# Kernel tuning notes

Measured on AMD Instinct MI355X. Metric: run time of the kernel, lower is better.

## Reference

```python
"""Hybrid bidirectional encoder layer (Hymba-style parallel head groups) run on two request batches with shared weights.

Per layer:
  h   = RMSNorm(x)
  qkv = h @ w_in                      (one combined projection, columns split between two head groups)
  oA  = 2-D neighbourhood attention    (8 heads, min(8,ROWS) x 16 clamped grid window, learned 2-D relative bias)
  oB  = dilated sliding-window attention (8 heads, (window, dilation) = (128,1),(512,4),(2048,16),
        outputs of the three patterns merged with softmax-denominator weights, ALiBi distance penalty)
  x   = x + concat(RMSNorm_A(oA), RMSNorm_B(oB)) @ w_out
  x   = x + SwiGLU(RMSNorm(x))
Final RMSNorm.

Inputs:  x_prompt (BATCH, SEQ, D_MODEL), x_sample (DEC_BATCH, DEC_SEQ, D_MODEL), weights.
Outputs: (y_prompt (BATCH, SEQ, D_MODEL), y_sample (DEC_BATCH, DEC_SEQ, D_MODEL)).
"""
import jax, jax.numpy as jnp
from jax import lax
import numpy as np

D_MODEL = 1024
BATCH = 4
SEQ = 4096
DEPTH = 1
DEC_BATCH = 32
DEC_SEQ = 2048

HEAD_DIM = 64
N_HEADS = D_MODEL // HEAD_DIM
NA_HEADS = N_HEADS // 2
DIL_HEADS = N_HEADS - NA_HEADS
NA_WIDTH = NA_HEADS * HEAD_DIM
DIL_WIDTH = DIL_HEADS * HEAD_DIM
QKV_WIDTH = 3 * (NA_WIDTH + DIL_WIDTH)
D_FF = -(-8 * D_MODEL // (3 * 256)) * 256
GRID_W = 64
NA_ROWS = 8
NA_COLS = 16
NA_KEY_COLS = 2 * NA_COLS
DIL_PATTERNS = ((128, 1), (512, 4), (2048, 16))
RMS_EPS = 1e-6
NEG = -1e30


def rms_norm(x, g):
    xf = x.astype(jnp.float32)
    y = xf * lax.rsqrt(jnp.mean(xf * xf, axis=-1, keepdims=True) + RMS_EPS)
    return (y * g.astype(jnp.float32)).astype(x.dtype)


def alibi_slopes(n):
    return np.array([2.0 ** (-8.0 * (i + 1) / n) for i in range(n)], dtype=np.float32)


def neighbourhood_attention(q, k, v, rpb):
    b, t, h, dh = q.shape
    rows = t // GRID_W
    kh = min(NA_ROWS, rows)
    nblk = GRID_W // NA_COLS
    qcol = np.arange(GRID_W).reshape(nblk, NA_COLS)
    kstart = np.clip(np.arange(nblk) * NA_COLS - NA_COLS // 2, 0, GRID_W - NA_KEY_COLS)
    kcol = kstart[:, None] + np.arange(NA_KEY_COLS)
    wstart = np.clip(qcol - NA_COLS // 2, 0, GRID_W - NA_COLS)
    kc3 = kcol[:, None, :]
    col_ok = (kc3 >= wstart[..., None]) & (kc3 < wstart[..., None] + NA_COLS)
    rel_c_idx = np.clip(kc3 - qcol[..., None] + NA_COLS - 1, 0, 2 * NA_COLS - 2)
    col_bias = rpb.astype(jnp.float32)[:, :, rel_c_idx]
    mask = jnp.asarray(col_ok)[:, None, :, None, :]

    qg = (q * (dh ** -0.5)).reshape(b, rows, nblk, NA_COLS, h, dh).transpose(1, 0, 2, 3, 4, 5)
    kg = k.reshape(b, rows, GRID_W, h, dh)[:, :, kcol]
    vg = v.reshape(b, rows, GRID_W, h, dh)[:, :, kcol]

    def row_fn(args):
        r, q_r = args
        rs = jnp.clip(r - kh // 2, 0, rows - kh)
        k_r = lax.dynamic_slice_in_dim(kg, rs, kh, axis=1)
        v_r = lax.dynamic_slice_in_dim(vg, rs, kh, axis=1)
        roff = rs + jnp.arange(kh) - r + NA_ROWS - 1
        bias = col_bias[:, roff].transpose(2, 0, 3, 1, 4)
        s = jnp.einsum('bnqhd,bknjhd->bnhqkj', q_r, k_r).astype(jnp.float32)
        s = jnp.where(mask, s + bias, NEG)
        p = jax.nn.softmax(s, axis=(-2, -1))
        o = jnp.einsum('bnhqkj,bknjhd->bnqhd', p.astype(v.dtype), v_r)
        return o.reshape(b, GRID_W, h, dh)

    out = lax.map(row_fn, (jnp.arange(rows), qg))
    return out.transpose(1, 0, 2, 3, 4).reshape(b, t, h, dh)


def dilated_branch(q, k, v, slopes, window, dilation):
    b, t, h, dh = q.shape
    half = window // (2 * dilation)
    L = t // dilation
    c = half
    nb = -(-L // c)
    lp = nb * c

    def phase(x):
        return x.reshape(b, L, dilation, h, dh).transpose(0, 2, 1, 3, 4)

    def band(x):
        xp = jnp.pad(phase(x), ((0, 0), (0, 0), (c, lp - L + c), (0, 0), (0, 0)))
        xp = xp.reshape(b, dilation, nb + 2, c, h, dh)
        return jnp.concatenate([xp[:, :, :-2], xp[:, :, 1:-1], xp[:, :, 2:]], axis=3)

    qp = jnp.pad(phase(q * (dh ** -0.5)), ((0, 0), (0, 0), (0, lp - L), (0, 0), (0, 0)))
    qp = qp.reshape(b, dilation, nb, c, h, dh)
    kb, vb = band(k), band(v)
    diff = np.arange(3 * c)[None, :] - c - np.arange(c)[:, None]
    lk = np.arange(nb)[:, None] * c - c + np.arange(3 * c)[None, :]
    valid = (np.abs(diff)[None] <= half) & (lk[:, None, :] >= 0) & (lk[:, None, :] < L)
    bias = -slopes[:, None, None] * jnp.asarray((dilation * np.abs(diff)).astype(np.float32))
    s = jnp.einsum('bpnqhd,bpnkhd->bpnhqk', qp, kb).astype(jnp.float32)
    s = jnp.where(jnp.asarray(valid)[:, None], s + bias, NEG)
    m = s.max(-1)
    e = jnp.exp(s - m[..., None])
    den = e.sum(-1)
    num = jnp.einsum('bpnhqk,bpnkhd->bpnqhd', e, vb.astype(jnp.float32))

    def unphase(x):
        x = x.reshape((b, dilation, lp) + x.shape[4:])[:, :, :L]
        x = jnp.swapaxes(x, 1, 2)
        return x.reshape((b, t) + x.shape[3:])

    return (unphase(m.transpose(0, 1, 2, 4, 3)), unphase(num), unphase(den.transpose(0, 1, 2, 4, 3)))


def dilated_attention(q, k, v, slopes):
    branches = [dilated_branch(q, k, v, slopes, w, d) for (w, d) in DIL_PATTERNS]
    m_all = jnp.stack([br[0] for br in branches])
    wts = jnp.exp(m_all - m_all.max(0))
    num = sum(wts[i][..., None] * branches[i][1] for i in range(len(branches)))
    den = sum(wts[i] * branches[i][2] for i in range(len(branches)))
    return num / den[..., None]


def encoder_layer(x, w_in, rpb, g_attn, g_na, g_dil, w_out, g_ffn, w_gate, w_up, w_down):
    b, t, _ = x.shape
    hn = rms_norm(x, g_attn)
    proj = hn @ w_in
    qa, ka, va, qd, kd, vd = jnp.split(proj, 6, axis=-1)
    heads = lambda z: z.reshape(b, t, -1, HEAD_DIM)
    slopes = jnp.asarray(alibi_slopes(DIL_HEADS))
    oa = neighbourhood_attention(heads(qa), heads(ka), heads(va), rpb).reshape(b, t, NA_WIDTH)
    od = dilated_attention(heads(qd), heads(kd), heads(vd), slopes).astype(x.dtype).reshape(b, t, DIL_WIDTH)
    mix = jnp.concatenate([rms_norm(oa, g_na), rms_norm(od, g_dil)], axis=-1)
    x = x + mix @ w_out
    hn = rms_norm(x, g_ffn)
    return x + (jax.nn.silu(hn @ w_gate) * (hn @ w_up)) @ w_down


def setup_inputs(seed: int = 0) -> dict:
    key = jax.random.key(seed)
    ks = jax.random.split(key, 14)
    nrm = lambda k_, shp, sc: jax.random.normal(k_, shp, jnp.float32) * sc
    gain = lambda k_, n: 1.0 + 0.01 * jax.random.normal(k_, (DEPTH, n), jnp.float32)
    return {
        "x_prompt": jax.random.normal(ks[0], (BATCH, SEQ, D_MODEL), jnp.float32),
        "x_sample": jax.random.normal(ks[1], (DEC_BATCH, DEC_SEQ, D_MODEL), jnp.float32),
        "w_in": nrm(ks[2], (DEPTH, D_MODEL, QKV_WIDTH), D_MODEL ** -0.5),
        "rpb": nrm(ks[3], (DEPTH, NA_HEADS, 2 * NA_ROWS - 1, 2 * NA_COLS - 1), 0.02),
        "g_attn": gain(ks[4], D_MODEL),
        "g_na": gain(ks[5], NA_WIDTH),
        "g_dil": gain(ks[6], DIL_WIDTH),
        "w_out": nrm(ks[7], (DEPTH, D_MODEL, D_MODEL), D_MODEL ** -0.5),
        "g_ffn": gain(ks[8], D_MODEL),
        "w_gate": nrm(ks[9], (DEPTH, D_MODEL, D_FF), D_MODEL ** -0.5),
        "w_up": nrm(ks[10], (DEPTH, D_MODEL, D_FF), D_MODEL ** -0.5),
        "w_down": nrm(ks[11], (DEPTH, D_FF, D_MODEL), D_FF ** -0.5),
        "g_final": 1.0 + 0.01 * jax.random.normal(ks[12], (D_MODEL,), jnp.float32),
    }


def reference(x_prompt, x_sample, w_in, rpb, g_attn, g_na, g_dil, w_out, g_ffn, w_gate, w_up, w_down, g_final):
    def trunk(x):
        for l in range(DEPTH):
            x = encoder_layer(x, w_in[l], rpb[l], g_attn[l], g_na[l], g_dil[l], w_out[l],
                              g_ffn[l], w_gate[l], w_up[l], w_down[l])
        return rms_norm(x, g_final)

    y_prompt = trunk(x_prompt)
    y_sample = trunk(x_sample)
    return (y_prompt, y_sample)
```

## Files before the change

kernel.hip:

```cpp
#include <hip/hip_runtime.h>
#include <hip/hip_cooperative_groups.h>
#include <cstdio>
#include <cstdint>
namespace cg = cooperative_groups;
namespace pg8 {
#define PG8_LAS __attribute__((address_space(3)))
typedef unsigned short bf16_t;
typedef short bf16x8 __attribute__((ext_vector_type(8)));
typedef float f32x4 __attribute__((ext_vector_type(4)));
typedef unsigned u32x4 __attribute__((ext_vector_type(4)));
constexpr int BM = 256, BK = 64, HALF = 128, HTB = HALF * BK * 2  , STAGE_BYTES = 8 * HTB, NXCD = 8, WGM = 8;

__host__ __device__ __forceinline__ int lds_byte(int r, int c) { const int st = (r >> 4) * 2 + (c >> 5), rr = r & 15, cc = c & 31, ob = rr * 64 + cc * 2; return st * 1024 + (ob ^ (((ob >> 9) & 1) << 5)); }
__host__ __device__ __forceinline__ void stage_rc(int b, int& R, int& C) { const int st = b / 1024, sb = b % 1024, swz = sb ^ (((sb >> 9) & 1) << 5); R = (st >> 1) * 16 + swz / 64; C = (st & 1) * 32 + (swz % 64) / 2; }
__host__ __device__ __forceinline__ int perm32(int rho) { const int n = rho >> 4, i = rho & 15; return 8 * (i >> 2) + 4 * n + (i & 3); }

struct Unit { int pm, pn; };
struct Gemm { const bf16_t* A; const bf16_t* Bt; int M, N, K; };

struct StaticOrder {
    int nM, nN, nwg, G, c;
    __host__ __device__ void init(int M, int N, int G_, int c_) { nM = M / BM; nN = N / BM; nwg = nM * nN; G = G_; c = c_; }
    __host__ __device__ bool next(int i, Unit& u) const {
        const long L = (long)i * G + c; if (L >= nwg) return false;
        int wgid = (int)L; { const int q = nwg / NXCD, r = nwg % NXCD, xcd = wgid % NXCD, off = wgid / NXCD; wgid = (xcd < r ? xcd * (q + 1) : r * (q + 1) + (xcd - r) * q) + off; }
        const int nig = WGM * nN, gid = wgid / nig, fm = gid * WGM, gsz = (nM - fm) < WGM ? (nM - fm) : WGM;
        u.pm = fm + ((wgid % nig) % gsz); u.pn = (wgid % nig) / gsz; return true;
    }
    __device__ __forceinline__ void a_ready(const Unit&) const {}
    __device__ __forceinline__ void done(const Unit&) const {}
};


typedef float f32x2_t __attribute__((ext_vector_type(2))); typedef __bf16 bf16x2_t __attribute__((ext_vector_type(2)));
__device__ __forceinline__ unsigned cvt_pk_bf16(float lo, float hi) { const f32x2_t v = {lo, hi}; const bf16x2_t b = __builtin_convertvector(v, bf16x2_t); return __builtin_bit_cast(unsigned, b); }
typedef unsigned u32x2 __attribute__((ext_vector_type(2)));

struct EpiStoreBf16 {
    static constexpr bool PERM = true, AFTER_DRAIN = false;
    bf16_t* O; int ldc;
    __device__ __forceinline__ void operator()(const f32x4 (&acc)[2][2][4][2], const Unit& u, int wr, int wc, int fr, int fq) const {
        const int row0 = u.pm * BM + wr * 64 + fr, col0 = u.pn * BM + wc * 32 + 8 * fq;
#pragma unroll
        for (int ai = 0; ai < 2; ++ai)
#pragma unroll
            for (int m = 0; m < 4; ++m) { bf16_t* rowp = O + (size_t)(row0 + ai * HALF + m * 16) * ldc + col0;
#pragma unroll
                for (int bj = 0; bj < 2; ++bj) { const f32x4 v0 = acc[ai][bj][m][0], v1 = acc[ai][bj][m][1];
                    u32x4 w; w.x = cvt_pk_bf16(v0[0], v0[1]); w.y = cvt_pk_bf16(v0[2], v0[3]); w.z = cvt_pk_bf16(v1[0], v1[1]); w.w = cvt_pk_bf16(v1[2], v1[3]);
                    *(u32x4*)(rowp + bj * HALF) = w; } }
    }
};

template <bool FIRST> struct EpiResid {
    static constexpr bool PERM = false, AFTER_DRAIN = false;
    const float* srow; const float* ginv; int split; const bf16_t* rb; bf16_t* ob; float* ss;
    __device__ __forceinline__ void operator()(const f32x4 (&acc)[2][2][4][2], const Unit& u, int wr, int wc, int fr, int fq) const {
        const int row0 = u.pm * BM + wr * 64 + fr, col0 = u.pn * BM + wc * 32 + 4 * fq;
        f32x4 gi[2][2];
#pragma unroll
        for (int bj = 0; bj < 2; ++bj)
#pragma unroll
            for (int n = 0; n < 2; ++n) gi[bj][n] = FIRST ? *(const f32x4*)(ginv + col0 + bj * HALF + n * 16) : (f32x4){1.f, 1.f, 1.f, 1.f};
#pragma unroll
        for (int ai = 0; ai < 2; ++ai)
#pragma unroll
            for (int m = 0; m < 4; ++m) { const int row = row0 + ai * HALF + m * 16;
                const bf16_t* rbp = rb + (size_t)row * 1024 + col0;
                const float sr = FIRST ? srow[row] : 1.0f;
                bf16_t* op = ob + (size_t)row * 1024 + col0;
                float s = 0.f;
#pragma unroll
                for (int bj = 0; bj < 2; ++bj)
#pragma unroll
                    for (int n = 0; n < 2; ++n) { const int c = bj * HALF + n * 16; f32x4 r;
                        { const u32x2 w = *(const u32x2*)(rbp + c); r = (f32x4){__uint_as_float(w.x << 16), __uint_as_float(w.x & 0xffff0000u), __uint_as_float(w.y << 16), __uint_as_float(w.y & 0xffff0000u)}; }
                        if (FIRST) r = r * gi[bj][n] * sr;
                        const f32x4 v = r + acc[ai][bj][m][n];
                        u32x2 w; w.x = cvt_pk_bf16(v[0], v[1]); w.y = cvt_pk_bf16(v[2], v[3]); *(u32x2*)(op + c) = w;
                        s += (v[0] * v[0] + v[1] * v[1]) + (v[2] * v[2] + v[3] * v[3]); }
                s += __shfl_xor(s, 16); s += __shfl_xor(s, 32); if (fq == 0) ss[(size_t)row * 16 + u.pn * 4 + wc] = s; }
    }
};

struct EpiSwiglu {
    static constexpr bool PERM = true, AFTER_DRAIN = false;
    bf16_t* H; int ldh; const float* ss;
    __device__ __forceinline__ void operator()(const f32x4 (&acc)[2][2][4][2], const Unit& u, int wr, int wc, int fr, int fq) const {
        const int row0 = u.pm * BM + wr * 64 + fr, f0 = u.pn * HALF + wc * 32 + 8 * fq;
#pragma unroll
        for (int ai = 0; ai < 2; ++ai)
#pragma unroll
            for (int m = 0; m < 4; ++m) { const int row = row0 + ai * HALF + m * 16;
                const f32x4* sp = (const f32x4*)(ss + (size_t)row * 16); const f32x4 a = sp[0], b = sp[1], c = sp[2], d = sp[3];
                const float tot = ((a[0] + a[1]) + (a[2] + a[3])) + ((b[0] + b[1]) + (b[2] + b[3])) + ((c[0] + c[1]) + (c[2] + c[3])) + ((d[0] + d[1]) + (d[2] + d[3]));
                const float rinv = 1.0f / sqrtf(tot * (1.0f / 1024.0f) + 1e-6f);
                float hv[8];
#pragma unroll
                for (int n = 0; n < 2; ++n)
#pragma unroll
                    for (int i = 0; i < 4; ++i) { const float g = acc[ai][0][m][n][i] * rinv, up = acc[ai][1][m][n][i] * rinv;
                        const float e = __builtin_amdgcn_exp2f(g * -1.4426950408889634f); hv[n * 4 + i] = g * __builtin_amdgcn_rcpf(1.0f + e) * up; }
                u32x4 w; w.x = cvt_pk_bf16(hv[0], hv[1]); w.y = cvt_pk_bf16(hv[2], hv[3]); w.z = cvt_pk_bf16(hv[4], hv[5]); w.w = cvt_pk_bf16(hv[6], hv[7]);
                *(u32x4*)(H + (size_t)row * ldh + f0) = w; }
    }
};

template <class Epi, class Sched, bool ALIGN_EPI = false, bool SP2 = false>
__device__ __forceinline__ void gemm_phase(PG8_LAS unsigned char* lds, const Gemm g, const Sched& S, const Epi& E, const int wid_in) {
    int lane_ = __builtin_amdgcn_mbcnt_hi(~0u, __builtin_amdgcn_mbcnt_lo(~0u, 0u)); asm volatile("" : "+v"(lane_)); const int wid = wid_in, lane = lane_ & 63, tid = wid * 64 + lane, wr = wid >> 2, wc = wid & 3, fr = lane & 15, fq = lane >> 4;
    const int K = g.K, nt = K / BK;
    unsigned voffA[2], voffB[2];
#pragma unroll
    for (int i = 0; i < 2; ++i) { int R, C; stage_rc(tid * 16 + i * 8192, R, C); const int Rb = Epi::PERM ? ((R & ~31) + perm32(R & 31)) : R;
        voffA[i] = (unsigned)(R * K + C) * 2u; voffB[i] = (unsigned)(Rb * K + C) * 2u; }
    const size_t kstep = (size_t)(BK * 2);
    const size_t hstep = (size_t)HALF * K * 2;
    const size_t tstep = 2 * hstep;
    const unsigned ldsw = (unsigned)wid * 1024u;
    const int aoff = lds_byte(wr * 64 + fr, fq * 8), boff = lds_byte(wc * 32 + fr, fq * 8);
#define PG8_SA(b, h) (((b) * 2 + (h)) * HTB)
#define PG8_SB(b, h) ((4 + (b) * 2 + (h)) * HTB)
#define PG8_STAGE(bufoff, gbase, voff) do { _Pragma("unroll") for (int _i = 0; _i < 2; ++_i) \
        __builtin_amdgcn_global_load_lds((const unsigned*)((const char*)(gbase) + (voff)[_i]), (PG8_LAS unsigned*)(lds + (bufoff) + ldsw + _i * 8192), 16, 0, 0); } while (0)
#define PG8_LDA(dst, b, h) do { _Pragma("unroll") for (int m = 0; m < 4; ++m) _Pragma("unroll") for (int k = 0; k < 2; ++k) dst[m][k] = *(const PG8_LAS bf16x8*)(lds + PG8_SA(b, h) + aoff + m * 2048 + k * 1024); } while (0)
#define PG8_LDB(dst, b, h) do { _Pragma("unroll") for (int n = 0; n < 2; ++n) _Pragma("unroll") for (int k = 0; k < 2; ++k) dst[n][k] = *(const PG8_LAS bf16x8*)(lds + PG8_SB(b, h) + boff + n * 2048 + k * 1024); } while (0)
#define PG8_MMA(ai, bj, At, Bt) do { __builtin_amdgcn_s_setprio(1); _Pragma("unroll") for (int m = 0; m < 4; ++m) _Pragma("unroll") for (int n = 0; n < 2; ++n) _Pragma("unroll") for (int k = 0; k < 2; ++k) \
        acc[ai][bj][m][n] = __builtin_amdgcn_mfma_f32_16x16x32_bf16(Bt[n][k], At[m][k], acc[ai][bj][m][n], 0, 0, 0); __builtin_amdgcn_s_setprio(0); } while (0)
#define PG8_WAIT_V(n) asm volatile("s_waitcnt vmcnt(" #n ")" ::: "memory")
#define PG8_WAIT_L(n) asm volatile("s_waitcnt lgkmcnt(" #n ")" ::: "memory")
#define PG8_BAR __builtin_amdgcn_s_barrier()
#define PG8_SCHED __builtin_amdgcn_sched_barrier(0)
    Unit cur, nxt; int ui = 0;
    if (!S.next(0, cur)) return;
    f32x4 acc[2][2][4][2];
#pragma unroll
    for (int a = 0; a < 2; ++a)
#pragma unroll
        for (int b = 0; b < 2; ++b)
#pragma unroll
            for (int m = 0; m < 4; ++m)
#pragma unroll
                for (int n = 0; n < 2; ++n) acc[a][b][m][n] = (f32x4){0.f, 0.f, 0.f, 0.f};
    bf16x8 At[4][2], B0[2][2], B1[2][2];
    const char* cA = (const char*)g.A + (size_t)cur.pm * tstep; const char* cB = (const char*)g.Bt + (size_t)cur.pn * tstep;
    S.a_ready(cur);
    if constexpr (SP2) {
        PG8_STAGE(PG8_SB(0, 0), cB, voffB); PG8_STAGE(PG8_SB(0, 1), cB + hstep, voffB); PG8_STAGE(PG8_SA(0, 0), cA, voffA); PG8_STAGE(PG8_SA(0, 1), cA + hstep, voffA);
        if (wr == 1) PG8_BAR;
        PG8_WAIT_V(2); PG8_BAR;
        PG8_STAGE(PG8_SB(1, 0), cB + kstep, voffB); PG8_STAGE(PG8_SA(1, 0), cA + kstep, voffA); PG8_STAGE(PG8_SB(1, 1), cB + hstep + kstep, voffB);
        PG8_WAIT_V(6); PG8_BAR;
    } else {
        PG8_STAGE(PG8_SB(0, 0), cB, voffB); PG8_STAGE(PG8_SA(0, 0), cA, voffA); PG8_STAGE(PG8_SB(0, 1), cB + hstep, voffB); PG8_STAGE(PG8_SA(0, 1), cA + hstep, voffA);
        if (wr == 1) PG8_BAR;
        PG8_WAIT_V(4); PG8_BAR;
        PG8_STAGE(PG8_SB(1, 0), cB + kstep, voffB); PG8_STAGE(PG8_SA(1, 0), cA + kstep, voffA); PG8_STAGE(PG8_SB(1, 1), cB + hstep + kstep, voffB);
        PG8_WAIT_V(6); PG8_BAR;
    }
    for (;;) {
        const bool has_next = S.next(ui + 1, nxt);
        const char* nA = has_next ? (const char*)g.A + (size_t)nxt.pm * tstep : cA; const char* nB = has_next ? (const char*)g.Bt + (size_t)nxt.pn * tstep : cB;
        for (int t = 0; t < nt; t += 2) {
            const bool last = (t == nt - 2);
            const char* a1 = cA + (size_t)(t + 1) * kstep;
            const char* a2 = last ? nA : cA + (size_t)(t + 2) * kstep; const char* b2 = last ? nB : cB + (size_t)(t + 2) * kstep;
            const char* a3 = a2 + kstep; const char* b3 = b2 + kstep;
            if (last && has_next) S.a_ready(nxt);
            if constexpr (SP2) {
            PG8_LDB(B0, 0, 0); PG8_LDB(B1, 0, 1); PG8_SCHED; PG8_LDA(At, 0, 0); PG8_STAGE(PG8_SA(1, 1), a1 + hstep, voffA);
            PG8_WAIT_V(8); PG8_WAIT_L(0); PG8_BAR; PG8_MMA(0, 0, At, B0); PG8_MMA(0, 1, At, B1); PG8_BAR; PG8_SCHED;
            PG8_LDA(At, 0, 1); PG8_STAGE(PG8_SB(0, 0), b2, voffB); PG8_STAGE(PG8_SB(0, 1), b2 + hstep, voffB); PG8_STAGE(PG8_SA(0, 0), a2, voffA);
            PG8_WAIT_V(8); PG8_WAIT_L(0); PG8_BAR; PG8_MMA(1, 0, At, B0); PG8_MMA(1, 1, At, B1); PG8_BAR; PG8_SCHED;
            PG8_LDB(B0, 1, 0); PG8_LDB(B1, 1, 1); PG8_SCHED; PG8_LDA(At, 1, 0); PG8_STAGE(PG8_SA(0, 1), a2 + hstep, voffA);
            PG8_WAIT_V(8); PG8_WAIT_L(0); PG8_BAR; PG8_MMA(0, 0, At, B0); PG8_MMA(0, 1, At, B1); PG8_BAR; PG8_SCHED;
            PG8_LDA(At, 1, 1); PG8_STAGE(PG8_SB(1, 0), b3, voffB); PG8_STAGE(PG8_SB(1, 1), b3 + hstep, voffB); PG8_STAGE(PG8_SA(1, 0), a3, voffA);
            PG8_WAIT_V(8); PG8_WAIT_L(0); PG8_BAR; PG8_MMA(1, 0, At, B0); PG8_MMA(1, 1, At, B1); PG8_BAR; PG8_SCHED;
            } else {
            PG8_LDB(B0, 0, 0); PG8_SCHED; PG8_LDA(At, 0, 0); PG8_STAGE(PG8_SA(1, 1), a1 + hstep, voffA);
            PG8_WAIT_L(8); PG8_BAR; PG8_WAIT_L(0); PG8_MMA(0, 0, At, B0); PG8_BAR; PG8_SCHED;
            PG8_LDB(B1, 0, 1); PG8_STAGE(PG8_SB(0, 0), b2, voffB);
            PG8_BAR; PG8_WAIT_L(0); PG8_MMA(0, 1, At, B1); PG8_BAR;
            PG8_LDA(At, 0, 1); PG8_STAGE(PG8_SA(0, 0), a2, voffA);
            PG8_BAR; PG8_WAIT_L(0); PG8_MMA(1, 0, At, B0); PG8_BAR; PG8_SCHED;
            PG8_STAGE(PG8_SB(0, 1), b2 + hstep, voffB);
            PG8_WAIT_V(6); PG8_BAR; PG8_MMA(1, 1, At, B1); PG8_BAR;
            PG8_LDB(B0, 1, 0); PG8_SCHED; PG8_LDA(At, 1, 0); PG8_STAGE(PG8_SA(0, 1), a2 + hstep, voffA);
            PG8_WAIT_L(8); PG8_BAR; PG8_WAIT_L(0); PG8_MMA(0, 0, At, B0); PG8_BAR; PG8_SCHED;
            PG8_LDB(B1, 1, 1); PG8_STAGE(PG8_SB(1, 0), b3, voffB);
            PG8_BAR; PG8_WAIT_L(0); PG8_MMA(0, 1, At, B1); PG8_BAR;
            PG8_LDA(At, 1, 1); PG8_STAGE(PG8_SA(1, 0), a3, voffA);
            PG8_BAR; PG8_WAIT_L(0); PG8_MMA(1, 0, At, B0); PG8_BAR; PG8_SCHED;
            PG8_STAGE(PG8_SB(1, 1), b3 + hstep, voffB);
            PG8_WAIT_V(6); PG8_BAR; PG8_MMA(1, 1, At, B1); PG8_BAR;
            }
        }
        if constexpr (ALIGN_EPI) { if (wr == 0) PG8_BAR; }
        if constexpr (!Epi::AFTER_DRAIN) { E(acc, cur, wr, wc, fr, fq); S.done(cur); }
        if (!has_next) break;
#pragma unroll
        for (int a = 0; a < 2; ++a)
#pragma unroll
            for (int b = 0; b < 2; ++b)
#pragma unroll
                for (int m = 0; m < 4; ++m)
#pragma unroll
                    for (int n = 0; n < 2; ++n) acc[a][b][m][n] = (f32x4){0.f, 0.f, 0.f, 0.f};
        cur = nxt; cA = nA; cB = nB; ++ui;
        if constexpr (ALIGN_EPI) { if (wr == 1) PG8_BAR; }
    }
    PG8_WAIT_V(0);
    if constexpr (!ALIGN_EPI) { if (wr == 0) PG8_BAR; }
    PG8_BAR;
    if constexpr (Epi::AFTER_DRAIN) { E.fused(acc, cur, wr, wc, fr, fq, lds, wid, lane); S.done(cur); }
#undef PG8_SA
#undef PG8_SB
#undef PG8_STAGE
#undef PG8_LDA
#undef PG8_LDB
#undef PG8_MMA
#undef PG8_WAIT_V
#undef PG8_WAIT_L
#undef PG8_BAR
#undef PG8_SCHED
}
}

constexpr int DM = 1024, NPROMPT = 4 * 4096, NSAMPLE = 32 * 2048, MROWS = NPROMPT + NSAMPLE;
constexpr int QKVW = 3072, DFF = 2816, GUW = 2 * DFF;
constexpr float LOG2E = 1.4426950408889634f, RMS_EPS = 1e-6f;
constexpr size_t MiB = 1u << 20;
constexpr size_t WS_WIN = 2 * MiB, WS_WO = 8 * MiB, WS_WGU = 10 * MiB, WS_WD = 22 * MiB, WS_SS = 28 * MiB;
constexpr size_t WS_XN = 34 * MiB;
constexpr size_t WS_MIX = 194 * MiB;
constexpr size_t WS_QKV = 354 * MiB;
constexpr size_t WS_SROW = 1 * MiB, WS_GINV = 1 * MiB + 512 * 1024;
constexpr size_t WS_END = 834 * MiB;
constexpr int RING_BYTES = 131072, LDS_BYTES = 147456;

#define LAS __attribute__((address_space(3)))
typedef unsigned short bf16_t;
typedef short bf16x8 __attribute__((ext_vector_type(8)));
typedef short v4i16 __attribute__((ext_vector_type(4)));
typedef float f32x4 __attribute__((ext_vector_type(4)));
typedef unsigned u32x4 __attribute__((ext_vector_type(4)));
typedef unsigned u32x2 __attribute__((ext_vector_type(2)));

typedef float f32x2_t __attribute__((ext_vector_type(2))); typedef __bf16 bf16x2_t __attribute__((ext_vector_type(2)));
__device__ __forceinline__ unsigned cvtpk(float lo, float hi) { const f32x2_t v = {lo, hi}; const bf16x2_t b = __builtin_convertvector(v, bf16x2_t); return __builtin_bit_cast(unsigned, b); }
__device__ __forceinline__ float wave_sum(float v) {
#pragma unroll
    for (int o = 1; o < 64; o <<= 1) v += __shfl_xor(v, o);
    return v;
}

namespace att {
constexpr int VRS = 160, VBUF = 32 * VRS, KRS = 144, KBUF = 32 * KRS, WBUF = VBUF + KBUF;
constexpr int LDS_TAB = 8 * WBUF + 256, LDS_EXCH = 98304, LDS_GAIN = 106496;
constexpr float RESCALE_THR = 6.0f;
constexpr float M_INIT = -4096.f;
typedef float f32x2 __attribute__((ext_vector_type(2)));
struct Tile { f32x4 o[4]; float la; float m; };
__device__ __forceinline__ f32x4 mfma16(bf16x8 a, bf16x8 b, f32x4 c) { return __builtin_amdgcn_mfma_f32_16x16x32_bf16(a, b, c, 0, 0, 0); }
__device__ __forceinline__ v4i16 trd(LAS const unsigned char* p) { return __builtin_amdgcn_ds_read_tr16_b64_v4i16((LAS v4i16*)p); }
__device__ __forceinline__ void tile_init(Tile& t) {
#pragma unroll
    for (int dt = 0; dt < 4; ++dt) t.o[dt] = (f32x4){0.f, 0.f, 0.f, 0.f};
    t.la = 0.f; t.m = M_INIT;
}
__device__ __forceinline__ bf16x8 tile_softmax(Tile& t, float (&x)[8]) {
    float mx = fmaxf(fmaxf(fmaxf(x[0], x[1]), fmaxf(x[2], x[3])), fmaxf(fmaxf(x[4], x[5]), fmaxf(x[6], x[7])));
    { const auto r16 = __builtin_amdgcn_permlane16_swap(__float_as_uint(mx), __float_as_uint(mx), false, false); mx = fmaxf(__uint_as_float(r16[0]), __uint_as_float(r16[1])); }
    { const auto r32 = __builtin_amdgcn_permlane32_swap(__float_as_uint(mx), __float_as_uint(mx), false, false); mx = fmaxf(__uint_as_float(r32[0]), __uint_as_float(r32[1])); }
    if (__any(mx > RESCALE_THR)) {
        const float d = fmaxf(mx, 0.f), alpha = __builtin_amdgcn_exp2f(-d); t.m += d;
#pragma unroll
        for (int i = 0; i < 8; ++i) x[i] -= d;
#pragma unroll
        for (int dt = 0; dt < 4; ++dt) t.o[dt] = t.o[dt] * alpha;
        t.la = t.la * alpha;
    }
    float p[8];
#pragma unroll
    for (int i = 0; i < 8; ++i) p[i] = __builtin_amdgcn_exp2f(x[i]);
    t.la += ((p[0] + p[1]) + (p[2] + p[3])) + ((p[4] + p[5]) + (p[6] + p[7]));
    u32x4 pw; pw.x = cvtpk(p[0], p[1]); pw.y = cvtpk(p[2], p[3]); pw.z = cvtpk(p[4], p[5]); pw.w = cvtpk(p[6], p[7]);
    return __builtin_bit_cast(bf16x8, pw);
}
__device__ __forceinline__ void tile_pv(Tile& t, const bf16x8 pf, const bf16x8 (&vf)[4]) {
#pragma unroll
    for (int dt = 0; dt < 4; ++dt) t.o[dt] = mfma16(vf[dt], pf, t.o[dt]);
}
__device__ __forceinline__ void read_vfrags(bf16x8 (&vf)[4], LAS const unsigned char* vp) {
#pragma unroll
    for (int dt = 0; dt < 4; ++dt) { const v4i16 lo = trd(vp + dt * 32), hi = trd(vp + 16 * VRS + dt * 32);
        vf[dt] = (bf16x8){lo[0], lo[1], lo[2], lo[3], hi[0], hi[1], hi[2], hi[3]}; }
}
template <int SH, int NT, int QS, int CS, int NP> __device__ __forceinline__ void dil_run(Tile (&tl)[NT], const bf16x8 (&qf)[NT][2], const bf16_t* qkv_seq, int h, int T, int qb, float sld, LAS unsigned char* vbuf, int lane) {
    constexpr int D = 1 << SH;
    const int n = lane & 15, g = lane >> 4;
    const int lo_t = 64 - (qb >> SH), hi_t = 64 + ((T - 1 - qb) >> SH);
    float relb[NT], rlo[NT], rhi[NT];
#pragma unroll
    for (int c = 0; c < NT; ++c) { const int off = 64 + CS * c + QS * n; relb[c] = (float)(4 * g - off); rlo[c] = (float)max(-64, lo_t - off); rhi[c] = (float)min(64, hi_t - off); }
    const char* kvbase = (const char*)(qkv_seq + 2048 + h * 64 + (lane & 7) * 8);
    const int vrow = lane >> 3;
    LAS unsigned char* vw = vbuf + vrow * VRS + (lane & 7) * 16;
    LAS unsigned char* kw = vbuf + VBUF + vrow * KRS + (lane & 7) * 16;
    LAS const unsigned char* vp = vbuf + (4 * g + (n >> 2)) * VRS + (n & 3) * 8;
    LAS const unsigned char* kr = vbuf + VBUF + n * KRS + g * 16;
    u32x4 kA[4], vA[4];
#define DIL_LOAD(p, KN, VN) do { \
    _Pragma("unroll") for (int i = 0; i < 4; ++i) { const int tok = min(max(qb + D * (32 * (p) + vrow + 8 * i - 64), 0), T - 1); \
        const char* rp = kvbase + (unsigned)tok * (unsigned)(QKVW * 2); KN[i] = *(const u32x4*)rp; VN[i] = *(const u32x4*)(rp + 1024); } } while (0)
#define DIL_STEP(p, KN, VN) do { \
        _Pragma("unroll") for (int i = 0; i < 4; ++i) *(LAS u32x4*)(kw + 8 * i * KRS) = KN[i]; \
        bf16x8 kf[2][2]; \
        _Pragma("unroll") for (int tt = 0; tt < 2; ++tt) { kf[tt][0] = *(LAS const bf16x8*)(kr + tt * 16 * KRS); kf[tt][1] = *(LAS const bf16x8*)(kr + tt * 16 * KRS + 64); } \
        _Pragma("unroll") for (int i = 0; i < 4; ++i) *(LAS u32x4*)(vw + 8 * i * VRS) = VN[i]; \
// ... 114 lines not shown
    LAS float* tab = (LAS float*)(lds + LDS_TAB);
    { LAS float* gl = (LAS float*)(lds + LDS_GAIN); for (int i = tid; i < 1024; i += 512) gl[i] = (i < 512) ? g_dil[i] : g_na[i - 512]; }
    for (int i = tid; i < 8 * 16 * 32; i += 512) { const int c = i & 31, rr = (i >> 5) & 15, hh = i >> 9; tab[i] = (c < 31 && rr < 15) ? rpb[(hh * 15 + rr) * 31 + c] * LOG2E : -INFINITY; }
    __syncthreads();
    LAS unsigned char* vbuf = lds + h * WBUF;
    LAS float* exch = (LAS float*)(lds + LDS_EXCH);
    int par = 0;
    {
        const float sl2 = -LOG2E * __builtin_amdgcn_exp2f(-(float)(h + 1));
        for (int rep = 0; rep < REP_DIL; ++rep)
        for (int item = vcu; item < 1280; item += G) {
            const int jr = item / G, u0r = (item - jr * G) >> 2; const int unit = (G == 256) ? jr * 64 + (u0r & ~7) + ((u0r + jr) & 7) : (item >> 2); const int pg = item & 3;
            int sb, T, u0;
            if (unit < 64) { sb = (unit >> 4) * 4096; T = 4096; u0 = (unit & 15) * 256; } else { const int uu = unit - 64; sb = NPROMPT + (uu >> 3) * 2048; T = 2048; u0 = (uu & 7) * 256; }
            const bf16_t* qkv_seq = qkv + (size_t)sb * QKVW;
            const bf16_t* qcolp = qkv_seq + 1536 + h * 64 + 8 * g;
            {
                const int ub = u0 + pg; Tile tl[4]; bf16x8 qf[4][2];
#pragma unroll
                for (int c = 0; c < 4; ++c) { tile_init(tl[c]); load_q(qf[c], qcolp + (size_t)(ub + 4 * c + 16 * n) * QKVW); }
#pragma unroll
                for (int c = 0; c < 4; ++c) { Tile t1[1]; bf16x8 q1[1][2]; t1[0] = tl[c]; q1[0][0] = qf[c][0]; q1[0][1] = qf[c][1];
                    dil_run<4, 1, 1, 0, 5>(t1, q1, qkv_seq, h, T, ub + 4 * c, sl2 * 16.0f, vbuf, lane);
                    tl[c] = t1[0]; }
#pragma unroll
                for (int c = 0; c < 4; ++c) load_q(qf[c], qcolp + (size_t)(ub + 64 * c + 4 * n) * QKVW);
                regroup(tl, vbuf, lane);
                dil_run<2, 4, 1, 16, 6>(tl, qf, qkv_seq, h, T, ub, sl2 * 4.0f, vbuf, lane);
                dil_run<0, 4, 4, 64, 12>(tl, qf, qkv_seq, h, T, ub, sl2, vbuf, lane);
#pragma unroll
                for (int c = 0; c < 4; ++c) {
                    int lane2 = lane; asm volatile("" : "+v"(lane2));
                    const int n2 = lane2 & 15, g2 = lane2 >> 4;
                    finish_tile(tl[c], exch + par * 128, h, (LAS const float*)(lds + LDS_GAIN) + h * 64 + 4 * g2, mix + (size_t)(sb + ub + 64 * c + 4 * n2) * DM + 512 + h * 64 + 4 * g2, lane2);
                    par ^= 1; }
            }
        }
    }
    {
        int lane_n = __builtin_amdgcn_mbcnt_hi(~0u, __builtin_amdgcn_mbcnt_lo(~0u, 0u)); asm volatile("" : "+v"(lane_n)); const int lane = lane_n & 63, n = lane & 15, g = lane >> 4;
        LAS const unsigned char* rpbh = (LAS const unsigned char*)(tab + h * (16 * 32));
        for (int rep = 0; rep < REP_NA; ++rep)
        for (int item = vcu; item < 1280; item += G) {
            const int qd = item >> 2, nb = item & 3;
            int sb, rows, r;
            if (qd < 64) { sb = (qd >> 4) * 4096; rows = 64; r = (qd & 15) * 4; } else { const int ii = qd - 64; sb = NPROMPT + (ii >> 3) * 2048; rows = 32; r = (ii & 7) * 4; }
            const bf16_t* qkv_seq = qkv + (size_t)sb * QKVW;
            Tile tl[4]; bf16x8 qf[4][2];
#pragma unroll
            for (int c = 0; c < 4; ++c) { tile_init(tl[c]); load_q(qf[c], qkv_seq + (size_t)((r + c) * 64 + 16 * nb + n) * QKVW + h * 64 + 8 * g); }
            na_quad(tl, qf, qkv_seq, h, r, rows, nb, rpbh, vbuf, lane);
#pragma unroll
            for (int c = 0; c < 4; ++c) { int lane2 = lane; asm volatile("" : "+v"(lane2)); const int n2 = lane2 & 15, g2 = lane2 >> 4;
                finish_tile(tl[c], exch + par * 128, h, (LAS const float*)(lds + LDS_GAIN) + 512 + h * 64 + 4 * g2, mix + (size_t)(sb + (r + c) * 64 + 16 * nb + n2) * DM + h * 64 + 4 * g2, lane2); par ^= 1; }
        }
    }
    __syncthreads();
}
}

__device__ __forceinline__ void transpose_item(const float* W, int K, int N, bf16_t* WT, int k0, int n0, int dst_row0, const float* kgain, float sn, LAS float* scr, int lane) {
#pragma unroll
    for (int i = 0; i < 32; ++i) { const int kk = 2 * i + (lane >> 5); float v = W[(size_t)(k0 + kk) * N + n0 + (lane & 31)] * sn; if (kgain) v *= kgain[k0 + kk]; scr[kk * 33 + (lane & 31)] = v; }
    asm volatile("s_waitcnt lgkmcnt(0)" ::: "memory");
    const int c = lane & 7;
#pragma unroll
    for (int j = 0; j < 4; ++j) { const int nn = (lane >> 3) + 8 * j; const LAS float* s = scr + (8 * c) * 33 + nn;
        u32x4 o; o.x = cvtpk(s[0 * 33], s[1 * 33]); o.y = cvtpk(s[2 * 33], s[3 * 33]); o.z = cvtpk(s[4 * 33], s[5 * 33]); o.w = cvtpk(s[6 * 33], s[7 * 33]);
        *(u32x4*)(WT + (size_t)(dst_row0 + nn) * K + k0 + 8 * c) = o; }
    asm volatile("s_waitcnt lgkmcnt(0)" ::: "memory");
}
template <bool TOBF> __device__ __forceinline__ void rms_row(const float* xrow, const float* gain, void* orow, int lane) {
    const f32x4* xr = (const f32x4*)xrow + lane; const f32x4* gr = (const f32x4*)gain + lane;
    f32x4 v[4]; float s = 0.f;
#pragma unroll
    for (int j = 0; j < 4; ++j) { v[j] = xr[64 * j]; s += (v[j][0] * v[j][0] + v[j][1] * v[j][1]) + (v[j][2] * v[j][2] + v[j][3] * v[j][3]); }
    const float rinv = 1.0f / sqrtf(wave_sum(s) * (1.0f / 1024.0f) + RMS_EPS);
#pragma unroll
    for (int j = 0; j < 4; ++j) { const f32x4 o = v[j] * rinv * gr[64 * j];
        if (TOBF) { u32x2 w; w.x = cvtpk(o[0], o[1]); w.y = cvtpk(o[2], o[3]); ((u32x2*)orow)[64 * j + lane] = w; }
        else ((f32x4*)orow)[64 * j + lane] = o; }
}

template <bool TOBF> __device__ __forceinline__ void rms_rows(const float* p0, const float* p1, const float* gain, void* obase, int gw, int NGW, int lane, float* srow) {
    f32x4 gr[4], a[4], b[4], c[4];
#pragma unroll
    for (int j = 0; j < 4; ++j) gr[j] = ((const f32x4*)gain)[64 * j + lane];
#define RR_LOAD(dst, mm) do { const int m_ = min((mm), MROWS - 1); const f32x4* xr_ = (const f32x4*)(m_ < NPROMPT ? p0 + (size_t)m_ * DM : p1 + (size_t)(m_ - NPROMPT) * DM) + lane; \
    _Pragma("unroll") for (int j = 0; j < 4; ++j) dst[j] = xr_[64 * j]; } while (0)
    RR_LOAD(a, gw); RR_LOAD(b, gw + NGW);
    for (int m = gw; m < MROWS; m += NGW) {
        RR_LOAD(c, m + 2 * NGW);
        float s = 0.f;
#pragma unroll
        for (int j = 0; j < 4; ++j) s += (a[j][0] * a[j][0] + a[j][1] * a[j][1]) + (a[j][2] * a[j][2] + a[j][3] * a[j][3]);
        const float rms = sqrtf(wave_sum(s) * (1.0f / 1024.0f) + RMS_EPS), rinv = 1.0f / rms;
        if (srow && lane == 0) srow[m] = rms;
#pragma unroll
        for (int j = 0; j < 4; ++j) { const f32x4 o = a[j] * rinv * gr[j];
            if (TOBF) { u32x2 w; w.x = cvtpk(o[0], o[1]); w.y = cvtpk(o[2], o[3]); ((u32x2*)obase)[(size_t)m * 256 + 64 * j + lane] = w; }
            else ((f32x4*)obase)[(size_t)m * 256 + 64 * j + lane] = o; }
#pragma unroll
        for (int j = 0; j < 4; ++j) { a[j] = b[j]; b[j] = c[j]; }
    }
#undef RR_LOAD
}

__device__ __forceinline__ void final_rows(const bf16_t* y, const float* ss, const float* gain, float* out, int gw, int NGW, int lane) {
    f32x4 gr[4]; u32x2 a[4], b[4], c[4]; float sa, sb, sc;
#pragma unroll
    for (int j = 0; j < 4; ++j) gr[j] = ((const f32x4*)gain)[64 * j + lane];
#define FR_LOAD(dst, sd, mm) do { const int m_ = min((mm), MROWS - 1); const u32x2* yr_ = (const u32x2*)(y + (size_t)m_ * DM) + lane; \
    _Pragma("unroll") for (int j = 0; j < 4; ++j) dst[j] = yr_[64 * j]; sd = ss[(size_t)m_ * 16 + (lane & 15)]; } while (0)
    FR_LOAD(a, sa, gw); FR_LOAD(b, sb, gw + NGW);
    for (int m = gw; m < MROWS; m += NGW) {
        FR_LOAD(c, sc, m + 2 * NGW);
        float t = sa; t += __shfl_xor(t, 1); t += __shfl_xor(t, 2); t += __shfl_xor(t, 4); t += __shfl_xor(t, 8);
        const float rinv = 1.0f / sqrtf(t * (1.0f / 1024.0f) + RMS_EPS);
#pragma unroll
        for (int j = 0; j < 4; ++j) { const f32x4 v = (f32x4){__uint_as_float(a[j].x << 16), __uint_as_float(a[j].x & 0xffff0000u), __uint_as_float(a[j].y << 16), __uint_as_float(a[j].y & 0xffff0000u)};
            ((f32x4*)out)[(size_t)m * 256 + 64 * j + lane] = v * rinv * gr[j]; }
#pragma unroll
        for (int j = 0; j < 4; ++j) { a[j] = b[j]; b[j] = c[j]; }
        sa = sb; sb = sc;
    }
#undef FR_LOAD
}

#define XB_TMO      128
#define XB_XCNT(j)  (256  + 64 * (j))
#define XB_XSUB(j)  (1280 + 64 * (j))
#define XB_XGEN(j)  (2304 + 64 * (j))
#define XB_TOP      3328
#define XB_TOPGEN   3392
#define XCD_BAR_WORDS 3456
#define XB_SPIN_CAP (1u << 18)

__device__ __forceinline__ unsigned xb_ld(unsigned* p)              { return __hip_atomic_load(p, __ATOMIC_RELAXED, __HIP_MEMORY_SCOPE_AGENT); }
__device__ __forceinline__ unsigned xb_add(unsigned* p, unsigned v) { return __hip_atomic_fetch_add(p, v, __ATOMIC_RELAXED, __HIP_MEMORY_SCOPE_AGENT); }
__device__ __forceinline__ unsigned xb_xcc_id() { return (unsigned)__builtin_amdgcn_s_getreg((3 << 11) | 20) & 0xFu; }
#define XB_SPIN(cond, bar) do { unsigned _sp = 0; while (cond) { __builtin_amdgcn_s_sleep(1); \
    if ((++_sp & 255u) == 0u) { if (xb_ld(&(bar)[XB_TMO])) break; if (_sp > XB_SPIN_CAP) { atomicAdd(&(bar)[XB_TMO], 1u); break; } } } } while (0)

struct XcdBarrier {
    unsigned* bar; unsigned x;
    volatile LAS unsigned* st;
};

__device__ __forceinline__ XcdBarrier xcd_barrier_post(unsigned* bar, volatile LAS unsigned* st) {
    XcdBarrier b; b.bar = bar; b.x = xb_xcc_id(); b.st = st;
    if (threadIdx.x == 0) (void)xb_add(&bar[XB_XCNT(b.x)], 1u);
    return b;
}
__device__ __forceinline__ void xcd_barrier_complete(unsigned* bar, unsigned x, unsigned& nloc, unsigned& nx) {
    const unsigned G = gridDim.x * gridDim.y * gridDim.z;
    unsigned sum, cnt, mine, sp = 0u;
    for (;;) {
        sum = 0u; cnt = 0u; mine = 0u;
#pragma unroll
        for (unsigned j = 0; j < 16; ++j) { const unsigned c = xb_ld(&bar[XB_XCNT(j)]); sum += c; cnt += (c > 0u) ? 1u : 0u; mine = (j == x) ? c : mine; }
        if (sum == G) break;
        __builtin_amdgcn_s_sleep(1);
        if ((++sp & 255u) == 0u) { if (xb_ld(&bar[XB_TMO])) break; if (sp > XB_SPIN_CAP) { atomicAdd(&bar[XB_TMO], 1u); break; } }
    }
    nloc = mine > 0u ? mine : 1u; nx = cnt > 0u ? cnt : 1u;
}

__device__ __forceinline__ void xcd_barrier(const XcdBarrier& b, const int wave) {
    asm volatile("s_waitcnt vmcnt(0)" ::: "memory");
    __syncthreads();
    if (wave == 0 && __builtin_amdgcn_mbcnt_hi(~0u, __builtin_amdgcn_mbcnt_lo(~0u, 0u)) == 0u) {
        unsigned* bar = b.bar;
        __builtin_amdgcn_s_waitcnt(0);
        unsigned nloc = b.st[0], nx = b.st[1];
        if (nloc == 0u) { xcd_barrier_complete(bar, b.x, nloc, nx); b.st[0] = nloc; b.st[1] = nx; }
        const unsigned old = xb_add(&bar[XB_XSUB(b.x)], 1u);
        const unsigned gen = old / nloc;
        if (old + 1u == (gen + 1u) * nloc) {
            __builtin_amdgcn_fence(__ATOMIC_RELEASE, "agent");
            asm volatile("s_waitcnt vmcnt(0)" ::: "memory");
            const unsigned og = xb_add(&bar[XB_TOP], 1u);
            const unsigned tg = og / nx;
            if (og + 1u == (tg + 1u) * nx) xb_add(&bar[XB_TOPGEN], 1u);
            else XB_SPIN(xb_ld(&bar[XB_TOPGEN]) == tg, bar);
            __builtin_amdgcn_fence(__ATOMIC_ACQUIRE, "agent");
            xb_add(&bar[XB_XGEN(b.x)], 1u);
            asm volatile("s_waitcnt vmcnt(0)" ::: "memory");
        } else {
            XB_SPIN(xb_ld(&bar[XB_XGEN(b.x)]) == gen, bar);
            __builtin_amdgcn_fence(__ATOMIC_ACQUIRE, "agent");
            asm volatile("s_waitcnt vmcnt(0)" ::: "memory");
        }
    }
    __syncthreads();
}

struct Args { const float* in[13]; float* out; unsigned char* ws; };

#define GRID_SYNC() do { asm volatile("s_waitcnt vmcnt(0)" ::: "memory"); grid.sync(); asm volatile("buffer_inv sc1\n\ts_waitcnt vmcnt(0)" ::: "memory"); } while (0)
#define XSYNC() xcd_barrier(xbar, wave)
__global__ void __launch_bounds__(512, 2) hymba_fwd(Args a) {
    extern __shared__ __attribute__((aligned(16))) unsigned char lds_raw[];
    cg::grid_group grid = cg::this_grid();
    LAS unsigned char* lds = (LAS unsigned char*)lds_raw;
    const int wave = __builtin_amdgcn_readfirstlane((int)threadIdx.x >> 6);
    volatile LAS unsigned* xst = (volatile LAS unsigned*)(lds + RING_BYTES + 64);
    if (threadIdx.x < 2) xst[threadIdx.x] = 0u;
    __syncthreads();
    const XcdBarrier xbar = xcd_barrier_post((unsigned*)(a.ws + 4096), xst);
    const int G = gridDim.x, bx = blockIdx.x, vcu = (G % 8 == 0) ? (bx % 8) * (G / 8) + bx / 8 : bx;
    unsigned char* ws = a.ws;
    bf16_t* Win_t = (bf16_t*)(ws + WS_WIN); bf16_t* Wo_t = (bf16_t*)(ws + WS_WO); bf16_t* Wgu_t = (bf16_t*)(ws + WS_WGU); bf16_t* Wd_t = (bf16_t*)(ws + WS_WD);
    float* SS = (float*)(ws + WS_SS); bf16_t* XN = (bf16_t*)(ws + WS_XN); bf16_t* MIX = (bf16_t*)(ws + WS_MIX); bf16_t* QKV = (bf16_t*)(ws + WS_QKV); bf16_t* HB = (bf16_t*)(ws + WS_QKV);
    const float* xp = a.in[0]; const float* xs = a.in[1];
    const int gw = vcu * 8 + wave, NGW = G * 8;

#ifndef REP_P0
#define REP_P0 1
#endif
    for (int rep0 = 0; rep0 < REP_P0; ++rep0) {
        int lane = __builtin_amdgcn_mbcnt_hi(~0u, __builtin_amdgcn_mbcnt_lo(~0u, 0u)); asm volatile("" : "+v"(lane)); lane &= 63;
        LAS float* scr = (LAS float*)(lds + wave * 16384);
        constexpr int I_IN = 16 * 96, I_O = 16 * 32, I_G = 16 * 88, I_D = 44 * 32, NITEMS = I_IN + I_O + 2 * I_G + I_D;
        for (int it = gw; it < NITEMS; it += NGW) {
            int r = it;
            if (r < I_IN) { const int kb = r / 96, nb = r % 96, n0 = 32 * nb; const float sn = (n0 < 512 || (n0 >= 1536 && n0 < 2048)) ? 0.125f * LOG2E : 1.0f;
                transpose_item(a.in[2], 1024, QKVW, Win_t, 64 * kb, n0, n0, nullptr, sn, scr, lane); continue; } r -= I_IN;
            if (r < I_O) { const int kb = r / 32, nb = r % 32; transpose_item(a.in[7], 1024, 1024, Wo_t, 64 * kb, 32 * nb, 32 * nb, nullptr, 1.0f, scr, lane); continue; } r -= I_O;
            if (r < 2 * I_G) { const int up = r >= I_G ? 1 : 0; if (up) r -= I_G; const int kb = r / 88, nb = r % 88, n0 = 32 * nb;
                transpose_item(up ? a.in[10] : a.in[9], 1024, DFF, Wgu_t, 64 * kb, n0, (n0 >> 7) * 256 + (n0 & 127) + up * 128, a.in[8], 1.0f, scr, lane); continue; } r -= 2 * I_G;
            { const int kb = r / 32, nb = r % 32; transpose_item(a.in[11], DFF, 1024, Wd_t, 64 * kb, 32 * nb, 32 * nb, nullptr, 1.0f, scr, lane); }
        }
        if (gw == 0) { float* gi = (float*)(ws + WS_GINV); for (int i = lane; i < 1024; i += 64) gi[i] = 1.0f / a.in[4][i]; }
        rms_rows<true>(xp, xs, a.in[4], XN, gw, NGW, lane, (float*)(ws + WS_SROW));
    }
    GRID_SYNC();
#ifdef REP_SYNC
    for (int rs_ = 0; rs_ < REP_SYNC; ++rs_) GRID_SYNC();
#endif
    {
        pg8::Gemm g{XN, Win_t, MROWS, QKVW, 1024}; pg8::StaticOrder S; S.init(MROWS, QKVW, G, bx);
        pg8::EpiStoreBf16 E{QKV, QKVW};
        pg8::gemm_phase<pg8::EpiStoreBf16, pg8::StaticOrder, true, true>(lds, g, S, E, wave);
#ifdef REP_P1
        pg8::gemm_phase<pg8::EpiStoreBf16, pg8::StaticOrder, true, true>(lds, g, S, E, wave);
#endif
    }
    XSYNC();
    att::attn_phase(lds, QKV, MIX, a.in[3], a.in[5], a.in[6], vcu, G, wave);
    XSYNC();
    {
        pg8::Gemm g{MIX, Wo_t, MROWS, 1024, 1024}; pg8::StaticOrder S; S.init(MROWS, 1024, G, bx);
        pg8::EpiResid<true> E{(const float*)(ws + WS_SROW), (const float*)(ws + WS_GINV), NPROMPT, XN, XN, SS};
        pg8::gemm_phase<pg8::EpiResid<true>, pg8::StaticOrder, true, true>(lds, g, S, E, wave);
#ifdef REP_P3
        pg8::gemm_phase<pg8::EpiResid<true>, pg8::StaticOrder, true, true>(lds, g, S, E, wave);
#endif
    }
    XSYNC();
    {
        pg8::Gemm g{XN, Wgu_t, MROWS, GUW, 1024}; pg8::StaticOrder S; S.init(MROWS, GUW, G, bx);
        pg8::EpiSwiglu E{HB, DFF, SS};
        pg8::gemm_phase<pg8::EpiSwiglu, pg8::StaticOrder, true, true>(lds, g, S, E, wave);
#ifdef REP_P4
        pg8::gemm_phase<pg8::EpiSwiglu, pg8::StaticOrder, true, true>(lds, g, S, E, wave);
#endif
    }
    XSYNC();
    {
        pg8::Gemm g{HB, Wd_t, MROWS, 1024, DFF}; pg8::StaticOrder S; S.init(MROWS, 1024, G, bx);
        pg8::EpiResid<false> E{nullptr, nullptr, 0, XN, MIX, SS};
        pg8::gemm_phase<pg8::EpiResid<false>, pg8::StaticOrder, true, true>(lds, g, S, E, wave);
    }
    XSYNC();
    { int l6 = __builtin_amdgcn_mbcnt_hi(~0u, __builtin_amdgcn_mbcnt_lo(~0u, 0u)); asm volatile("" : "+v"(l6)); l6 &= 63;
      final_rows(MIX, SS, a.in[12], a.out, gw, NGW, l6); }
}

extern "C" void kernel_launch(void* const* d_in, const int* in_sizes, int n_in, void* d_out, int out_size, void* d_ws, size_t ws_size, hipStream_t stream) {
    static int grid = 0;
    if (grid == 0) {
        if (n_in != 13 || out_size != MROWS * DM || ws_size < WS_END) { fprintf(stderr, "kernel_launch: unexpected shapes (n_in %d out %d ws %zu)\n", n_in, out_size, ws_size); grid = -1; return; }
        int dev = 0, cus = 0, per_cu = 0;
        hipGetDevice(&dev); hipDeviceGetAttribute(&cus, hipDeviceAttributeMultiprocessorCount, dev);
        if (hipFuncSetAttribute((const void*)hymba_fwd, hipFuncAttributeMaxDynamicSharedMemorySize, LDS_BYTES) != hipSuccess) { fprintf(stderr, "kernel_launch: hipFuncSetAttribute failed\n"); }
        if (hipOccupancyMaxActiveBlocksPerMultiprocessor(&per_cu, (const void*)hymba_fwd, 512, LDS_BYTES) != hipSuccess || per_cu < 1) { fprintf(stderr, "kernel_launch: occupancy query says %d\n", per_cu); per_cu = 1; }
        (void)hipGetLastError();
        grid = cus * per_cu;
    }
    if (grid < 0) return;
    if (hipMemsetAsync(d_ws, 0, 32768, stream) != hipSuccess) { fprintf(stderr, "kernel_launch: memset of the barrier words failed\n"); return; }
    Args a{};
    for (int i = 0; i < 13; ++i) a.in[i] = (const float*)d_in[i];
    a.out = (float*)d_out; a.ws = (unsigned char*)d_ws;
    void* args[] = {&a};
    hipError_t e = hipLaunchCooperativeKernel((const void*)hymba_fwd, dim3(grid), dim3(512), args, LDS_BYTES, stream);
    if (e != hipSuccess) fprintf(stderr, "cooperative launch failed: %s (grid %d)\n", hipGetErrorString(e), grid);
}
```

Measured before the change: 2.614 ms.

## Read fp32 residual directly in out-proj epilogue; cache SwiGLU row rinv in LDS

The out-projection residual epilogue now reads the original fp32 input rows instead of reconstructing them from the bf16 normalized activations times inverse gain and row RMS. This drops the srow/ginv side tables and their setup, and avoids the bf16 rounding in the residual. The cost is twice the bytes read per residual element. The SwiGLU epilogue computes each row's inverse RMS once per M-tile into an LDS table and reuses it across N tiles. This trades repeated 64-byte SS reads and reductions for LDS lookups, and adds a dependence on LDS space beyond the ring buffer.

```diff
diff --git a/kernel.hip b/kernel.hip
--- a/kernel.hip
+++ b/kernel.hip
@@ -54,28 +54,23 @@
 
 template <bool FIRST> struct EpiResid {
     static constexpr bool PERM = false, AFTER_DRAIN = false;
-    const float* srow; const float* ginv; int split; const bf16_t* rb; bf16_t* ob; float* ss;
+    const float* xp; const float* xs; int split; const bf16_t* rb; bf16_t* ob; float* ss;
     __device__ __forceinline__ void operator()(const f32x4 (&acc)[2][2][4][2], const Unit& u, int wr, int wc, int fr, int fq) const {
         const int row0 = u.pm * BM + wr * 64 + fr, col0 = u.pn * BM + wc * 32 + 4 * fq;
-        f32x4 gi[2][2];
-#pragma unroll
-        for (int bj = 0; bj < 2; ++bj)
-#pragma unroll
-            for (int n = 0; n < 2; ++n) gi[bj][n] = FIRST ? *(const f32x4*)(ginv + col0 + bj * HALF + n * 16) : (f32x4){1.f, 1.f, 1.f, 1.f};
 #pragma unroll
         for (int ai = 0; ai < 2; ++ai)
 #pragma unroll
             for (int m = 0; m < 4; ++m) { const int row = row0 + ai * HALF + m * 16;
-                const bf16_t* rbp = rb + (size_t)row * 1024 + col0;
-                const float sr = FIRST ? srow[row] : 1.0f;
+                const float* rp = FIRST ? ((row < split ? xp + (size_t)row * 1024 : xs + (size_t)(row - split) * 1024) + col0) : nullptr;
+                const bf16_t* rbp = FIRST ? nullptr : rb + (size_t)row * 1024 + col0;
                 bf16_t* op = ob + (size_t)row * 1024 + col0;
                 float s = 0.f;
 #pragma unroll
                 for (int bj = 0; bj < 2; ++bj)
 #pragma unroll
                     for (int n = 0; n < 2; ++n) { const int c = bj * HALF + n * 16; f32x4 r;
-                        { const u32x2 w = *(const u32x2*)(rbp + c); r = (f32x4){__uint_as_float(w.x << 16), __uint_as_float(w.x & 0xffff0000u), __uint_as_float(w.y << 16), __uint_as_float(w.y & 0xffff0000u)}; }
-                        if (FIRST) r = r * gi[bj][n] * sr;
+                        if (FIRST) r = *(const f32x4*)(rp + c);
+                        else { const u32x2 w = *(const u32x2*)(rbp + c); r = (f32x4){__uint_as_float(w.x << 16), __uint_as_float(w.x & 0xffff0000u), __uint_as_float(w.y << 16), __uint_as_float(w.y & 0xffff0000u)}; }
                         const f32x4 v = r + acc[ai][bj][m][n];
                         u32x2 w; w.x = cvt_pk_bf16(v[0], v[1]); w.y = cvt_pk_bf16(v[2], v[3]); *(u32x2*)(op + c) = w;
                         s += (v[0] * v[0] + v[1] * v[1]) + (v[2] * v[2] + v[3] * v[3]); }
@@ -85,16 +80,25 @@
 
 struct EpiSwiglu {
     static constexpr bool PERM = true, AFTER_DRAIN = false;
-    bf16_t* H; int ldh; const float* ss;
+    bf16_t* H; int ldh; const float* ss; PG8_LAS float* rtab;
+    mutable int pm_c;
     __device__ __forceinline__ void operator()(const f32x4 (&acc)[2][2][4][2], const Unit& u, int wr, int wc, int fr, int fq) const {
         const int row0 = u.pm * BM + wr * 64 + fr, f0 = u.pn * HALF + wc * 32 + 8 * fq;
-#pragma unroll
-        for (int ai = 0; ai < 2; ++ai)
-#pragma unroll
-            for (int m = 0; m < 4; ++m) { const int row = row0 + ai * HALF + m * 16;
+        PG8_LAS float* rt = rtab + (wr * 4 + wc) * 128;
+        if (u.pm != pm_c) {
+            pm_c = u.pm;
+            const int L = fq * 16 + fr;
+#pragma unroll
+            for (int k = 0; k < 2; ++k) { const int t = L + 64 * k, row = u.pm * BM + wr * 64 + (t >> 6) * HALF + (t & 63);
                 const f32x4* sp = (const f32x4*)(ss + (size_t)row * 16); const f32x4 a = sp[0], b = sp[1], c = sp[2], d = sp[3];
                 const float tot = ((a[0] + a[1]) + (a[2] + a[3])) + ((b[0] + b[1]) + (b[2] + b[3])) + ((c[0] + c[1]) + (c[2] + c[3])) + ((d[0] + d[1]) + (d[2] + d[3]));
-                const float rinv = 1.0f / sqrtf(tot * (1.0f / 1024.0f) + 1e-6f);
+                rt[t] = 1.0f / sqrtf(tot * (1.0f / 1024.0f) + 1e-6f); }
+        }
+#pragma unroll
+        for (int ai = 0; ai < 2; ++ai)
+#pragma unroll
+            for (int m = 0; m < 4; ++m) { const int row = row0 + ai * HALF + m * 16;
+                const float rinv = rt[ai * 64 + m * 16 + fr];
                 float hv[8];
 #pragma unroll
                 for (int n = 0; n < 2; ++n)
@@ -234,7 +238,6 @@
 constexpr size_t WS_XN = 34 * MiB;
 constexpr size_t WS_MIX = 194 * MiB;
 constexpr size_t WS_QKV = 354 * MiB;
-constexpr size_t WS_SROW = 1 * MiB, WS_GINV = 1 * MiB + 512 * 1024;
 constexpr size_t WS_END = 834 * MiB;
 constexpr int RING_BYTES = 131072, LDS_BYTES = 147456;
 
@@ -515,7 +518,7 @@
         else ((f32x4*)orow)[64 * j + lane] = o; }
 }
 
-template <bool TOBF> __device__ __forceinline__ void rms_rows(const float* p0, const float* p1, const float* gain, void* obase, int gw, int NGW, int lane, float* srow) {
+template <bool TOBF> __device__ __forceinline__ void rms_rows(const float* p0, const float* p1, const float* gain, void* obase, int gw, int NGW, int lane) {
     f32x4 gr[4], a[4], b[4], c[4];
 #pragma unroll
     for (int j = 0; j < 4; ++j) gr[j] = ((const f32x4*)gain)[64 * j + lane];
@@ -527,8 +530,7 @@
         float s = 0.f;
 #pragma unroll
         for (int j = 0; j < 4; ++j) s += (a[j][0] * a[j][0] + a[j][1] * a[j][1]) + (a[j][2] * a[j][2] + a[j][3] * a[j][3]);
-        const float rms = sqrtf(wave_sum(s) * (1.0f / 1024.0f) + RMS_EPS), rinv = 1.0f / rms;
-        if (srow && lane == 0) srow[m] = rms;
+        const float rinv = 1.0f / sqrtf(wave_sum(s) * (1.0f / 1024.0f) + RMS_EPS);
 #pragma unroll
         for (int j = 0; j < 4; ++j) { const f32x4 o = a[j] * rinv * gr[j];
             if (TOBF) { u32x2 w; w.x = cvtpk(o[0], o[1]); w.y = cvtpk(o[2], o[3]); ((u32x2*)obase)[(size_t)m * 256 + 64 * j + lane] = w; }
@@ -664,8 +666,7 @@
                 transpose_item(up ? a.in[10] : a.in[9], 1024, DFF, Wgu_t, 64 * kb, n0, (n0 >> 7) * 256 + (n0 & 127) + up * 128, a.in[8], 1.0f, scr, lane); continue; } r -= 2 * I_G;
             { const int kb = r / 32, nb = r % 32; transpose_item(a.in[11], DFF, 1024, Wd_t, 64 * kb, 32 * nb, 32 * nb, nullptr, 1.0f, scr, lane); }
         }
-        if (gw == 0) { float* gi = (float*)(ws + WS_GINV); for (int i = lane; i < 1024; i += 64) gi[i] = 1.0f / a.in[4][i]; }
-        rms_rows<true>(xp, xs, a.in[4], XN, gw, NGW, lane, (float*)(ws + WS_SROW));
+        rms_rows<true>(xp, xs, a.in[4], XN, gw, NGW, lane);
     }
     GRID_SYNC();
 #ifdef REP_SYNC
@@ -684,7 +685,7 @@
     XSYNC();
     {
         pg8::Gemm g{MIX, Wo_t, MROWS, 1024, 1024}; pg8::StaticOrder S; S.init(MROWS, 1024, G, bx);
-        pg8::EpiResid<true> E{(const float*)(ws + WS_SROW), (const float*)(ws + WS_GINV), NPROMPT, XN, XN, SS};
+        pg8::EpiResid<true> E{xp, xs, NPROMPT, nullptr, XN, SS};
         pg8::gemm_phase<pg8::EpiResid<true>, pg8::StaticOrder, true, true>(lds, g, S, E, wave);
 #ifdef REP_P3
         pg8::gemm_phase<pg8::EpiResid<true>, pg8::StaticOrder, true, true>(lds, g, S, E, wave);
@@ -693,7 +694,7 @@
     XSYNC();
     {
         pg8::Gemm g{XN, Wgu_t, MROWS, GUW, 1024}; pg8::StaticOrder S; S.init(MROWS, GUW, G, bx);
-        pg8::EpiSwiglu E{HB, DFF, SS};
+        pg8::EpiSwiglu E{HB, DFF, SS, (LAS float*)(lds + RING_BYTES + 1024), -1};
         pg8::gemm_phase<pg8::EpiSwiglu, pg8::StaticOrder, true, true>(lds, g, S, E, wave);
 #ifdef REP_P4
         pg8::gemm_phase<pg8::EpiSwiglu, pg8::StaticOrder, true, true>(lds, g, S, E, wave);
```

Measured after the change: 2.515 ms. 1.04x faster.
